# Performance work log

Measured on AMD Instinct MI355X. Metric: run time of the kernel, lower is better.

## Reference

```python
"""Hybrid diffusion / flow-matching backbone: 2 interleaved layers over latent tokens with a context prefix.

Inputs:
  x      (BATCH, SEQ, D_MODEL)      noisy latent tokens on a GRID_W-wide grid (row = t // GRID_W, col = t % GRID_W)
  c      (BATCH, D_MODEL)           per-sample conditioning vector (timestep + pooled condition)
  ctx    (BATCH, CTX_LEN, D_MODEL)  context tokens (no grid, no position)
  c_ctx  (D_MODEL,)                 learned conditioning vector used for context tokens
  plus stacked per-layer weights.
Output:
  (BATCH, SEQ, D_MODEL) latent stream after DEPTH layers.

Layer i uses token mixer (i mod 2): 0 = multi-head latent attention (low-rank KV, decoupled 2-D axial rotary key),
1 = windowed grouped-query attention (+-128 tokens, per-head sink logit, banded blocks). Every layer is followed by a
squared-ReLU MLP. Every sub-layer: adaLN (shift, scale, gate from SiLU(cond)) + sandwich RMSNorm.
Context tokens share all weights, use c_ctx for modulation, and read only context tokens; latent queries read all
context keys plus their latent keys in one softmax.
"""
import jax, jax.numpy as jnp
from jax import lax

D_MODEL = 2048
BATCH = 2
SEQ = 16384
DEPTH = 2

GRID_W = 64
CTX_LEN = 256
N_MIXERS = 2
D_FF = 4 * D_MODEL
ROPE_BASE = 10000.0
NORM_EPS = 1e-6
Q_BLOCK = 128
NEG_INF = -1e30

MLA_HEADS = 16
MLA_Q_LORA = 512
MLA_KV_LORA = 512
MLA_NOPE = 128
MLA_ROPE = 64
MLA_V = 128

SWA_HEADS = 32
SWA_KV_HEADS = 4
SWA_HEAD_DIM = 64
SWA_WINDOW = 128

N_MLA_LAYERS = (DEPTH + 1) // 2
N_SWA_LAYERS = DEPTH // 2


def rmsnorm(x, g):
    xf = x.astype(jnp.float32)
    y = xf * lax.rsqrt(jnp.mean(xf * xf, axis=-1, keepdims=True) + NORM_EPS)
    return (y * g.astype(jnp.float32)).astype(x.dtype)


def axial_angles(n_tokens, rot_dim):
    rows = n_tokens // GRID_W
    row = jnp.repeat(jnp.arange(rows, dtype=jnp.float32), GRID_W)
    col = jnp.tile(jnp.arange(GRID_W, dtype=jnp.float32), rows)
    n_freq = rot_dim // 4
    freqs = ROPE_BASE ** (-jnp.arange(n_freq, dtype=jnp.float32) / n_freq)
    return jnp.concatenate([row[:, None] * freqs, col[:, None] * freqs], axis=-1)


def apply_rope(x, cos, sin):
    half = x.shape[-1] // 2
    x1, x2 = x[..., :half], x[..., half:]
    return jnp.concatenate([x1 * cos - x2 * sin, x1 * sin + x2 * cos], axis=-1)


def mla_mixer(h_lat, h_ctx, w_in, g_qa, g_kva, w_qb, w_kvb, w_out, cos, sin, need_ctx):
    B, S, _ = h_lat.shape
    n_qk = MLA_NOPE + MLA_ROPE
    scale = n_qk ** -0.5

    def queries(q_a):
        q = (rmsnorm(q_a, g_qa) @ w_qb).reshape(q_a.shape[0], q_a.shape[1], MLA_HEADS, n_qk)
        return q[..., :MLA_NOPE], q[..., MLA_NOPE:]

    def keys_values(c_kv):
        kv = (rmsnorm(c_kv, g_kva) @ w_kvb).reshape(c_kv.shape[0], c_kv.shape[1], MLA_HEADS, MLA_NOPE + MLA_V)
        return kv[..., :MLA_NOPE], kv[..., MLA_NOPE:]

    def attend(qn, qr, kn, kr, v):
        s = jnp.einsum('bqhd,bkhd->bhqk', qn, kn) + jnp.einsum('bqhr,bkr->bhqk', qr, kr)
        p = jax.nn.softmax(s.astype(jnp.float32) * scale, axis=-1).astype(v.dtype)
        o = jnp.einsum('bhqk,bkhv->bqhv', p, v)
        return o.reshape(o.shape[0], o.shape[1], MLA_HEADS * MLA_V)

    p_l = h_lat @ w_in
    qn_l, qr_l = queries(p_l[..., :MLA_Q_LORA])
    qr_l = apply_rope(qr_l, cos[:, None], sin[:, None])
    kn_l, v_l = keys_values(p_l[..., MLA_Q_LORA:MLA_Q_LORA + MLA_KV_LORA])
    kr_l = apply_rope(p_l[..., MLA_Q_LORA + MLA_KV_LORA:], cos, sin)

    p_c = h_ctx @ (w_in if need_ctx else w_in[:, MLA_Q_LORA:])
    p_c_kv = p_c[..., p_c.shape[-1] - (MLA_KV_LORA + MLA_ROPE):]
    kn_c, v_c = keys_values(p_c_kv[..., :MLA_KV_LORA])
    kr_c = p_c_kv[..., MLA_KV_LORA:]

    kn_all = jnp.concatenate([kn_c, kn_l], axis=1)
    kr_all = jnp.concatenate([kr_c, kr_l], axis=1)
    v_all = jnp.concatenate([v_c, v_l], axis=1)

    def block(i):
        st = i * Q_BLOCK
        qn = lax.dynamic_slice_in_dim(qn_l, st, Q_BLOCK, axis=1)
        qr = lax.dynamic_slice_in_dim(qr_l, st, Q_BLOCK, axis=1)
        return attend(qn, qr, kn_all, kr_all, v_all)

    o_l = lax.map(block, jnp.arange(S // Q_BLOCK))
    o_l = jnp.moveaxis(o_l, 0, 1).reshape(B, S, MLA_HEADS * MLA_V)
    out_l = o_l @ w_out
    if need_ctx:
        qn_c, qr_c = queries(p_c[..., :MLA_Q_LORA])
        out_c = attend(qn_c, qr_c, kn_c, kr_c, v_c) @ w_out
    else:
        out_c = None
    return out_l, out_c


def swa_mixer(h_lat, h_ctx, w_qkv, sink, w_out, cos, sin, need_ctx):
    B, S, _ = h_lat.shape
    L = h_ctx.shape[1]
    G = SWA_HEADS // SWA_KV_HEADS
    dq = SWA_HEADS * SWA_HEAD_DIM
    dkv = SWA_KV_HEADS * SWA_HEAD_DIM
    scale = SWA_HEAD_DIM ** -0.5
    sink_g = sink.astype(jnp.float32).reshape(SWA_KV_HEADS, G)

    def attend(q, k, v, mask):
        s = jnp.einsum('bqkgd,bskd->bkgqs', q, k).astype(jnp.float32) * scale
        if mask is not None:
            s = jnp.where(mask, s, NEG_INF)
        sk = jnp.broadcast_to(sink_g[None, :, :, None, None], s.shape[:-1] + (1,))
        p = jax.nn.softmax(jnp.concatenate([s, sk], axis=-1), axis=-1)[..., :-1].astype(v.dtype)
        o = jnp.einsum('bkgqs,bskd->bqkgd', p, v)
        return o.reshape(o.shape[0], o.shape[1], dq)

    p_l = h_lat @ w_qkv
    q_l = apply_rope(p_l[..., :dq].reshape(B, S, SWA_KV_HEADS, G, SWA_HEAD_DIM), cos[:, None, None], sin[:, None, None])
    k_l = apply_rope(p_l[..., dq:dq + dkv].reshape(B, S, SWA_KV_HEADS, SWA_HEAD_DIM), cos[:, None], sin[:, None])
    v_l = p_l[..., dq + dkv:].reshape(B, S, SWA_KV_HEADS, SWA_HEAD_DIM)

    p_c = h_ctx @ (w_qkv if need_ctx else w_qkv[:, dq:])
    p_c_kv = p_c[..., p_c.shape[-1] - 2 * dkv:]
    k_c = p_c_kv[..., :dkv].reshape(B, L, SWA_KV_HEADS, SWA_HEAD_DIM)
    v_c = p_c_kv[..., dkv:].reshape(B, L, SWA_KV_HEADS, SWA_HEAD_DIM)

    pad = ((0, 0), (SWA_WINDOW, SWA_WINDOW), (0, 0), (0, 0))
    kp = jnp.pad(k_l, pad)
    vp = jnp.pad(v_l, pad)
    span = Q_BLOCK + 2 * SWA_WINDOW
    ctx_mask = jnp.ones((Q_BLOCK, L), dtype=bool)

    def block(i):
        st = i * Q_BLOCK
        q = lax.dynamic_slice_in_dim(q_l, st, Q_BLOCK, axis=1)
        kw = lax.dynamic_slice_in_dim(kp, st, span, axis=1)
        vw = lax.dynamic_slice_in_dim(vp, st, span, axis=1)
        qpos = st + jnp.arange(Q_BLOCK)
        kpos = st - SWA_WINDOW + jnp.arange(span)
        band = (jnp.abs(qpos[:, None] - kpos[None, :]) <= SWA_WINDOW) & (kpos >= 0)[None, :] & (kpos < S)[None, :]
        mask = jnp.concatenate([ctx_mask, band], axis=1)
        return attend(q, jnp.concatenate([k_c, kw], axis=1), jnp.concatenate([v_c, vw], axis=1), mask)

    o_l = lax.map(block, jnp.arange(S // Q_BLOCK))
    o_l = jnp.moveaxis(o_l, 0, 1).reshape(B, S, dq)
    out_l = o_l @ w_out
    if need_ctx:
        q_c = p_c[..., :dq].reshape(B, L, SWA_KV_HEADS, G, SWA_HEAD_DIM)
        out_c = attend(q_c, k_c, v_c, None) @ w_out
    else:
        out_c = None
    return out_l, out_c


def sq_relu_mlp(h, w_in, w_out):
    return jnp.square(jax.nn.relu(h @ w_in)) @ w_out


def _w(key, shape, fan_in, scale=1.0):
    return jax.random.normal(key, shape, jnp.float32) * (scale * fan_in ** -0.5)


def setup_inputs(seed: int = 0) -> dict:
    key = jax.random.key(seed)
    ks = jax.random.split(key, 20)
    D = D_MODEL
    return {
        'x': jax.random.normal(ks[0], (BATCH, SEQ, D), jnp.float32),
        'c': jax.random.normal(ks[1], (BATCH, D), jnp.float32),
        'ctx': jax.random.normal(ks[2], (BATCH, CTX_LEN, D), jnp.float32),
        'c_ctx': jax.random.normal(ks[3], (D,), jnp.float32),
        'w_mod': _w(ks[4], (DEPTH, D, 6 * D), D, 0.5),
        'b_mod': 0.02 * jax.random.normal(ks[5], (DEPTH, 6 * D), jnp.float32),
        'g_norm': 1.0 + 0.1 * jax.random.normal(ks[6], (DEPTH, 4, D), jnp.float32),
        'w_ff_in': _w(ks[7], (DEPTH, D, D_FF), D),
        'w_ff_out': _w(ks[8], (DEPTH, D_FF, D), D_FF),
        'mla_w_in': _w(ks[9], (N_MLA_LAYERS, D, MLA_Q_LORA + MLA_KV_LORA + MLA_ROPE), D),
        'mla_g_qa': 1.0 + 0.1 * jax.random.normal(ks[10], (N_MLA_LAYERS, MLA_Q_LORA), jnp.float32),
        'mla_g_kva': 1.0 + 0.1 * jax.random.normal(ks[11], (N_MLA_LAYERS, MLA_KV_LORA), jnp.float32),
        'mla_w_qb': _w(ks[12], (N_MLA_LAYERS, MLA_Q_LORA, MLA_HEADS * (MLA_NOPE + MLA_ROPE)), MLA_Q_LORA),
        'mla_w_kvb': _w(ks[13], (N_MLA_LAYERS, MLA_KV_LORA, MLA_HEADS * (MLA_NOPE + MLA_V)), MLA_KV_LORA),
        'mla_w_out': _w(ks[14], (N_MLA_LAYERS, MLA_HEADS * MLA_V, D), MLA_HEADS * MLA_V),
        'swa_w_qkv': _w(ks[15], (N_SWA_LAYERS, D, (SWA_HEADS + 2 * SWA_KV_HEADS) * SWA_HEAD_DIM), D),
        'swa_sink': 0.5 * jax.random.normal(ks[16], (N_SWA_LAYERS, SWA_HEADS), jnp.float32),
        'swa_w_out': _w(ks[17], (N_SWA_LAYERS, SWA_HEADS * SWA_HEAD_DIM, D), SWA_HEADS * SWA_HEAD_DIM),
    }


def reference(x, c, ctx, c_ctx, w_mod, b_mod, g_norm, w_ff_in, w_ff_out,
              mla_w_in, mla_g_qa, mla_g_kva, mla_w_qb, mla_w_kvb, mla_w_out,
              swa_w_qkv, swa_sink, swa_w_out):
    S = x.shape[1]
    ang_mla = axial_angles(S, MLA_ROPE)
    ang_swa = axial_angles(S, SWA_HEAD_DIM)
    cos_mla, sin_mla = jnp.cos(ang_mla).astype(x.dtype), jnp.sin(ang_mla).astype(x.dtype)
    cos_swa, sin_swa = jnp.cos(ang_swa).astype(x.dtype), jnp.sin(ang_swa).astype(x.dtype)

    s = ctx
    for i in range(DEPTH):
        need_ctx = i < DEPTH - 1
        mod_l = (jax.nn.silu(c) @ w_mod[i] + b_mod[i])[:, None, :]
        mod_c = jax.nn.silu(c_ctx) @ w_mod[i] + b_mod[i]
        sh_a, sc_a, gt_a, sh_f, sc_f, gt_f = jnp.split(mod_l, 6, axis=-1)
        csh_a, csc_a, cgt_a, csh_f, csc_f, cgt_f = jnp.split(mod_c, 6, axis=-1)

        h_l = rmsnorm(x, g_norm[i, 0]) * (1.0 + sc_a) + sh_a
        h_c = rmsnorm(s, g_norm[i, 0]) * (1.0 + csc_a) + csh_a
        j = i // N_MIXERS
        if i % N_MIXERS == 0:
            y_l, y_c = mla_mixer(h_l, h_c, mla_w_in[j], mla_g_qa[j], mla_g_kva[j], mla_w_qb[j],
                                 mla_w_kvb[j], mla_w_out[j], cos_mla, sin_mla, need_ctx)
        else:
            y_l, y_c = swa_mixer(h_l, h_c, swa_w_qkv[j], swa_sink[j], swa_w_out[j],
                                 cos_swa, sin_swa, need_ctx)
        x = x + gt_a * rmsnorm(y_l, g_norm[i, 1])

        f_l = rmsnorm(x, g_norm[i, 2]) * (1.0 + sc_f) + sh_f
        x = x + gt_f * rmsnorm(sq_relu_mlp(f_l, w_ff_in[i], w_ff_out[i]), g_norm[i, 3])

        if need_ctx:
            s = s + cgt_a * rmsnorm(y_c, g_norm[i, 1])
            f_c = rmsnorm(s, g_norm[i, 2]) * (1.0 + csc_f) + csh_f
            s = s + cgt_f * rmsnorm(sq_relu_mlp(f_c, w_ff_in[i], w_ff_out[i]), g_norm[i, 3])
    return x
```

## Files before the change

### kernel.hip

```cpp
#include <hip/hip_runtime.h>
#include <hip/hip_cooperative_groups.h>
#include <cstdio>
#include <cstdint>
namespace cg = cooperative_groups;

constexpr int DM = 2048, SEQ = 16384, CTXL = 256, TB = SEQ + CTXL  , NROW = 2 * TB  , DFF = 8192;
constexpr int NP1 = 1280  , NQ = 3072, NKV = 4096, NQKV = 2560;
constexpr float NORM_EPS = 1e-6f;
__device__ __forceinline__ int lane_id_v() { int l; asm volatile("v_mbcnt_lo_u32_b32 %0, -1, 0\n\tv_mbcnt_hi_u32_b32 %0, -1, %0" : "=v"(l)); return l; }
namespace pg8 {
#define PG8_LAS __attribute__((address_space(3)))
typedef unsigned short bf16_t;
typedef short bf16x8 __attribute__((ext_vector_type(8)));
typedef float f32x4 __attribute__((ext_vector_type(4)));
typedef unsigned u32x4 __attribute__((ext_vector_type(4)));
constexpr int BM = 256, BK = 64, HALF = 128, HTB = HALF * BK * 2  , STAGE_BYTES = 8 * HTB, NXCD = 8, WGM = 8;

__host__ __device__ __forceinline__ int lds_byte(int r, int c) { const int st = (r >> 4) * 2 + (c >> 5), rr = r & 15, cc = c & 31, ob = rr * 64 + cc * 2; return st * 1024 + (ob ^ (((ob >> 9) & 1) << 5)); }
__host__ __device__ __forceinline__ void stage_rc(int b, int& R, int& C) { const int st = b / 1024, sb = b % 1024, swz = sb ^ (((sb >> 9) & 1) << 5); R = (st >> 1) * 16 + swz / 64; C = (st & 1) * 32 + (swz % 64) / 2; }
__host__ __device__ __forceinline__ int perm32(int rho) { const int n = rho >> 4, i = rho & 15; return 8 * (i >> 2) + 4 * n + (i & 3); }

struct Unit { int pm, pn, kc; };
struct Gemm { const bf16_t* A; const bf16_t* Bt; int M, N, K, lda, ldb; };

struct StaticOrder {
    int nM, nN, nwg, G, c;
    __host__ __device__ void init(int M, int N, int G_, int c_) { nM = M / BM; nN = N / BM; nwg = nM * nN; G = G_; c = c_; }
    __host__ __device__ bool next(int i, Unit& u) const {
        const long L = (long)i * G + c; if (L >= nwg) return false;
        int wgid = (int)L; { const int q = nwg / NXCD, r = nwg % NXCD, xcd = wgid % NXCD, off = wgid / NXCD; wgid = (xcd < r ? xcd * (q + 1) : r * (q + 1) + (xcd - r) * q) + off; }
        const int nig = WGM * nN, gid = wgid / nig, fm = gid * WGM, gsz = (nM - fm) < WGM ? (nM - fm) : WGM;
        u.pm = fm + ((wgid % nig) % gsz); u.pn = (wgid % nig) / gsz; return true;
    }
    __device__ __forceinline__ void a_ready(const Unit&) const {}
    __device__ __forceinline__ void done(const Unit&) const {}
};


__device__ __forceinline__ unsigned cvt_pk_bf16(float lo, float hi) { unsigned r; asm volatile("v_cvt_pk_bf16_f32 %0, %1, %2" : "=v"(r) : "v"(lo), "v"(hi)); return r; }

struct RowSched {
    int nM, nN, nwg, G, c, skipctx;
    __device__ void init(int nM_, int nN_, int G_, int c_, int skipctx_) { nM = nM_; nN = nN_; nwg = nM * nN; G = G_; c = c_; skipctx = skipctx_; }
    __device__ bool next(int i, Unit& u) const {
        const long L = (long)i * G + c; if (L >= nwg) return false;
        int wgid = (int)L; { const int q = nwg / NXCD, r = nwg % NXCD, xcd = wgid % NXCD, off = wgid / NXCD; wgid = (xcd < r ? xcd * (q + 1) : r * (q + 1) + (xcd - r) * q) + off; }
        const int nig = WGM * nN, gid = wgid / nig, fm = gid * WGM, gsz = (nM - fm) < WGM ? (nM - fm) : WGM;
        int pm = fm + ((wgid % nig) % gsz); u.pn = (wgid % nig) / gsz;
        if (skipctx) pm += 1 + (pm >= 64 ? 1 : 0);
        u.pm = pm; u.kc = 0; return true;
    }
    __device__ __forceinline__ void a_ready(const Unit&) const {}
    __device__ __forceinline__ void done(const Unit&) const {}
};

struct CtxSplitSched {
    int nN, NKC, nwg, G, c;
    __device__ void init(int nN_, int NKC_, int G_, int c_) { nN = nN_; NKC = NKC_; nwg = 2 * nN * NKC; G = G_; c = c_; }
    __device__ bool next(int i, Unit& u) const {
        const long L = (long)i * G + c; if (L >= nwg) return false;
        const int l = (int)L, t = l / NKC; u.kc = l - t * NKC; u.pn = t % nN; u.pm = (t / nN) ? 65 : 0; return true;
    }
    __device__ __forceinline__ void a_ready(const Unit&) const {}
    __device__ __forceinline__ void done(const Unit&) const {}
};

template <int MODE> struct Epi {
    static constexpr bool PERM = true, AFTER_DRAIN = false;
    bf16_t* O; int ldc;
    float* ssq;
    const float* rssq;
    bf16_t* KR;
    const float* rtab; const float* ctab;
    float* part;
    __device__ __forceinline__ void operator()(const f32x4 (&acc)[2][2][4][2], const Unit& u, int wr, int wc, int fr, int fq) const {
        const int pm = u.pm, pn = u.pn;
        const bool isctx = (pm == 0) || (pm == 65);
        const int tbase = (pm > 65 ? pm - 66 : pm - 1) * 256;
#pragma unroll
        for (int ai = 0; ai < 2; ++ai)
#pragma unroll
            for (int m = 0; m < 4; ++m) {
                const int rt = ai * HALF + wr * 64 + m * 16 + fr;
                const int row = pm * BM + rt;
                const int t = tbase + rt;
                float rs = 1.f;
                if (MODE == 2 || MODE == 3) rs = __builtin_amdgcn_rsqf(rssq[row] * (1.0f / 512.0f) + 1e-6f);
                float sq = 0.f;
#pragma unroll
                for (int bj = 0; bj < 2; ++bj) {
                    const int col = pn * BM + bj * HALF + wc * 32 + 8 * fq;
                    f32x4 v0 = acc[ai][bj][m][0], v1 = acc[ai][bj][m][1];
                    if (MODE == 6) { float* pp = part + ((size_t)u.kc * 512 + (pm == 65 ? 256 : 0) + rt) * ldc + col; *(f32x4*)pp = v0; *(f32x4*)(pp + 4) = v1; continue; }
                    if (MODE == 2 || MODE == 3) { v0 = v0 * rs; v1 = v1 * rs; }
                    if (MODE == 0 || MODE == 1) sq += (v0[0] * v0[0] + v0[1] * v0[1]) + (v0[2] * v0[2] + v0[3] * v0[3]) + (v1[0] * v1[0] + v1[1] * v1[1]) + (v1[2] * v1[2] + v1[3] * v1[3]);
                    bool dorope = false; int i0 = 0;
                    if (MODE == 2) { const int hc = col % 192; dorope = (!isctx) && (hc >= 128); i0 = (hc - 128) >> 1; }
                    if (MODE == 5) { dorope = (!isctx) && (col < 2304); i0 = (col & 63) >> 1; }
                    if (MODE == 1) { dorope = (!isctx) && (pn == 4) && (col < 1088); i0 = (col - 1024) >> 1; }
                    if (MODE == 1 || MODE == 2 || MODE == 5) {
                        if (dorope) {
                            const float* tb = (i0 < 16) ? (rtab + ((t >> 6) * 16 + i0) * 2) : (ctab + ((t & 63) * 16 + (i0 - 16)) * 2);
                            const f32x4 c0 = *(const f32x4*)tb, c1 = *(const f32x4*)(tb + 4);
                            f32x4 w0, w1;
                            w0[0] = v0[0] * c0[0] - v0[1] * c0[1]; w0[1] = v0[0] * c0[1] + v0[1] * c0[0];
                            w0[2] = v0[2] * c0[2] - v0[3] * c0[3]; w0[3] = v0[2] * c0[3] + v0[3] * c0[2];
                            w1[0] = v1[0] * c1[0] - v1[1] * c1[1]; w1[1] = v1[0] * c1[1] + v1[1] * c1[0];
                            w1[2] = v1[2] * c1[2] - v1[3] * c1[3]; w1[3] = v1[2] * c1[3] + v1[3] * c1[2];
                            v0 = w0; v1 = w1;
                        }
                    }
                    if (MODE == 4) {
#pragma unroll
                        for (int e = 0; e < 4; ++e) { const float a = fmaxf(v0[e], 0.f), b = fmaxf(v1[e], 0.f); v0[e] = a * a; v1[e] = b * b; }
                    }
                    u32x4 w; w.x = cvt_pk_bf16(v0[0], v0[1]); w.y = cvt_pk_bf16(v0[2], v0[3]); w.z = cvt_pk_bf16(v1[0], v1[1]); w.w = cvt_pk_bf16(v1[2], v1[3]);
                    if (MODE == 1 && pn == 4) { if (col < 1088) *(u32x4*)(KR + (size_t)row * 64 + (col - 1024)) = w; }
                    else *(u32x4*)(O + (size_t)row * ldc + col) = w;
                }
                if (MODE == 0 || MODE == 1) {
                    if (MODE == 0 || pn < 4) {
                        sq += __shfl_xor(sq, 16); sq += __shfl_xor(sq, 32);
                        if (fq == 0) atomicAdd(ssq + (MODE == 1 ? (size_t)(pn >> 1) * NROW : (size_t)0) + row, sq);
                    }
                }
            }
    }
};

template <class Epi, class Sched, bool ALIGN_EPI = false, bool SP2 = false>
__device__ __forceinline__ void gemm_phase(PG8_LAS unsigned char* lds, const Gemm g, const Sched& S, const Epi& E, const int wave_) {
// ... 267 lines not shown
    RESC(alA); WAITV(); __syncthreads(); ROT();
  }
  SBAR(); SCORE(pB0, pB1, bc, NT - 1);
  finishSM(pA0, pA1, alA, l_reg, pa0, pa1, pa2, pa3); SBAR();
  pv_all<NCB>(o, vb0 + bp, pa0, pa1, pa2, pa3); partialSM(pB0, pB1, m_reg, alB, C, THRS);
  RESC(alB);
  finishSM(pB0, pB1, alB, l_reg, pa0, pa1, pa2, pa3); SBAR();
  pv_all<NCB>(o, vb0 + bc, pa0, pa1, pa2, pa3);
  l_reg += __builtin_amdgcn_exp2f(sinkl2 - m_reg * C);
  const int lane2 = lane_id_v(), r32e = lane2 & 31, hie = lane2 >> 5;
  if (hie == 0) li_l[r32e] = l_reg; asm volatile("s_waitcnt lgkmcnt(0)" ::: "memory");
  float rli[16];
#pragma unroll
  for (int r = 0; r < 16; ++r) rli[r] = __builtin_amdgcn_rcpf(li_l[crow(r, hie)]);
  bf16_t* Ow = Ob + (long)(wid * 32) * ldo;
#pragma unroll
  for (int r = 0; r < 16; ++r) { const int orow = crow(r, hie);
#pragma unroll
    for (int d0 = 0; d0 < NCB; ++d0) Ow[(long)orow * ldo + d0 * 32 + r32e] = (bf16_t)(cvtpk(o[d0][r] * rli[r], 0.f) & 0xffffu); }
  __syncthreads();
#undef TROW
#undef DMA
#undef WAITV
#undef SCORE
#undef RESC
#undef ROT
}
}

constexpr size_t MiB = 1u << 20;
constexpr size_t WS_MOD = 0;
constexpr size_t WS_SSQ = 512 * 1024;
constexpr size_t WS_ROPE = 1792 * 1024;
constexpr size_t CTL_ZERO_BYTES = 2 * MiB;
constexpr size_t WS_XC = 2 * MiB;
constexpr size_t WS_WIN = 8 * MiB, WS_WQB = 13 * MiB, WS_WKVB = 16 * MiB, WS_WOM = 20 * MiB, WS_WF1 = 28 * MiB, WS_WF2 = 92 * MiB, WS_WQKV = 156 * MiB, WS_WOS = 166 * MiB;
constexpr size_t WS_S1 = 176 * MiB;
constexpr size_t WS_S2 = 306 * MiB;
constexpr size_t WS_G = 436 * MiB;
constexpr size_t WS_Q = WS_G, WS_KV = WS_G + 196 * MiB, WS_KR = WS_G + 456 * MiB;
constexpr size_t WS_PART = WS_G + 520 * MiB;
constexpr size_t WS_END = WS_PART + 64 * MiB;
static_assert((size_t)NROW * 2048 * 2 == 130 * MiB && WS_SSQ + 8 * (size_t)NROW * 4 <= WS_ROPE && (size_t)NROW * NQ * 2 <= 196 * MiB && (size_t)NROW * NKV * 2 <= 260 * MiB, "ws map");

#define LAS __attribute__((address_space(3)))
typedef unsigned short bf16_t;
typedef float f32x4 __attribute__((ext_vector_type(4)));
typedef unsigned u32x4 __attribute__((ext_vector_type(4)));
typedef unsigned u32x2 __attribute__((ext_vector_type(2)));
constexpr int LDS_BYTES = 3 * 40960 + 2048 + 32768;
constexpr int N_PHASES = 17;
#ifndef PROBE_PH
#define PROBE_PH -1
#endif
#ifndef PROBE_PH2
#define PROBE_PH2 -1
#endif
#if PROBE_PH >= 0
#define rep_PROBE0 (rep_ != 0)
#define REP(k) for (int rep_ = 0; rep_ < ((((PROBE_PH) >> (k)) & 1) ? 2 : 1); ++rep_)
#define SSQP(i) (rep_ ? SSQ + 6 * NROW : SSQ + (i) * NROW)
#else
#define rep_PROBE0 false
#define REP(k)
#define SSQP(i) (SSQ + (i) * NROW)
#endif

struct Args { const float* in[18]; float* out; unsigned char* ws; int ph_lo, ph_hi; };

__device__ __forceinline__ float wave_sum(float v) {
#pragma unroll
  for (int o = 1; o < 64; o <<= 1) v += __shfl_xor(v, o);
  return v;
}
__device__ __forceinline__ unsigned pk2(float lo, float hi) { unsigned r; asm volatile("v_cvt_pk_bf16_f32 %0, %1, %2" : "=v"(r) : "v"(lo), "v"(hi)); return r; }

__device__ __forceinline__ int dest_row(int mode, int n) {
  if (mode == 1) { if (n < 1024) return n; const int j = n - 1024; return 1024 + (((j & 31) << 1) | (j >> 5)); }
  if (mode == 2) { const int h = n / 192, d = n - h * 192; if (d < 128) return n; const int j = d - 128; return h * 192 + 128 + (((j & 31) << 1) | (j >> 5)); }
  if (mode == 3) { if (n >= 2304) return n; const int d = n & 63; return (n & ~63) + (((d & 31) << 1) | (d >> 5)); }
  return n;
}
__device__ __forceinline__ void tr_item(const float* __restrict__ W, int K, int N, bf16_t* __restrict__ WT, const float* __restrict__ ks, int mode, LAS float* scr, int item, int lane) {
  const int nkb = K / 64, nb = item / nkb, kb = item - nb * nkb, k0 = 64 * kb, n0 = 32 * nb;
  float wv[32];
#pragma unroll
  for (int i = 0; i < 32; ++i) wv[i] = W[(size_t)(k0 + 2 * i + (lane >> 5)) * N + n0 + (lane & 31)];
  if (ks) {
#pragma unroll
    for (int i = 0; i < 32; ++i) wv[i] *= ks[k0 + 2 * i + (lane >> 5)];
  }
#pragma unroll
  for (int i = 0; i < 32; ++i) scr[(2 * i + (lane >> 5)) * 33 + (lane & 31)] = wv[i];
  asm volatile("s_waitcnt lgkmcnt(0)" ::: "memory");
  const int c = lane & 7;
#pragma unroll
  for (int j = 0; j < 4; ++j) { const int n = (lane >> 3) + 8 * j; const LAS float* s = scr + (8 * c) * 33 + n;
    u32x4 o; o.x = pk2(s[0 * 33], s[1 * 33]); o.y = pk2(s[2 * 33], s[3 * 33]); o.z = pk2(s[4 * 33], s[5 * 33]); o.w = pk2(s[6 * 33], s[7 * 33]);
    *(u32x4*)(WT + (size_t)dest_row(mode, n0 + n) * K + k0 + 8 * c) = o; }
  asm volatile("s_waitcnt lgkmcnt(0)" ::: "memory");
}

__device__ __forceinline__ float silu_f(float x) { return x / (1.f + __expf(-x)); }

constexpr int TT0 = 16 * 9, TT1 = 4 * 24, TT2 = 4 * 32, TT3 = 16 * 16, TT4 = 16 * 64, TT6 = 64 * 16, TT8 = 16 * 20, TT9 = 16 * 16;
constexpr int N_TILES = TT0 + TT1 + TT2 + TT3 + 2 * TT4 + 2 * TT6 + TT8 + TT9;
__device__ __forceinline__ void tr_tile(const float* __restrict__ W, int K, int N, bf16_t* __restrict__ WT, const float* __restrict__ ks, int mode, LAS unsigned char* lds, int tile, int tid) {
  constexpr int PITCH = 264;
  const int nnb = (N + 127) / 128, kb = tile / nnb, nb = tile - kb * nnb, k0 = kb * 128, n0 = nb * 128;
  const int c4 = (tid & 31) * 4, r0 = tid >> 5; const bool colok = (n0 + c4) < N;
  f32x4 v[8];
#pragma unroll
  for (int p = 0; p < 8; ++p) v[p] = colok ? *(const f32x4*)(W + (size_t)(k0 + r0 + 16 * p) * N + n0 + c4) : (f32x4){0.f, 0.f, 0.f, 0.f};
#pragma unroll
  for (int p = 0; p < 8; ++p) { const int r = r0 + 16 * p; f32x4 x = v[p]; if (ks) x = x * ks[k0 + r];
    u32x2 w; w.x = pk2(x[0], x[1]); w.y = pk2(x[2], x[3]); *(LAS u32x2*)(lds + r * PITCH + c4 * 2) = w; }
  __syncthreads();
#pragma unroll
  for (int p = 0; p < 4; ++p) { const int q = tid + 512 * p, c16 = q & 15, n = q >> 4;
    if (n0 + n < N) { const LAS unsigned short* s = (const LAS unsigned short*)(lds + (8 * c16) * PITCH + 2 * n);
      u32x4 o;
      o.x = (unsigned)s[0 * (PITCH / 2)] | ((unsigned)s[1 * (PITCH / 2)] << 16); o.y = (unsigned)s[2 * (PITCH / 2)] | ((unsigned)s[3 * (PITCH / 2)] << 16);
      o.z = (unsigned)s[4 * (PITCH / 2)] | ((unsigned)s[5 * (PITCH / 2)] << 16); o.w = (unsigned)s[6 * (PITCH / 2)] | ((unsigned)s[7 * (PITCH / 2)] << 16);
      *(u32x4*)(WT + (size_t)dest_row(mode, n0 + n) * K + k0 + 8 * c16) = o; } }
  __syncthreads();
}
__device__ __forceinline__ void tr_dispatch(const Args& a, int it, LAS unsigned char* lds, int tid) {
  unsigned char* ws = a.ws;
  int r = it; const float* W; int K, N, mode = 0; const float* ks = nullptr; bf16_t* dst;
  if (r < TT0) { W = a.in[9]; K = 2048; N = 1088; mode = 1; dst = (bf16_t*)(ws + WS_WIN); }
  else if ((r -= TT0) < TT1) { W = a.in[12]; K = 512; N = 3072; mode = 2; ks = a.in[10]; dst = (bf16_t*)(ws + WS_WQB); }
  else if ((r -= TT1) < TT2) { W = a.in[13]; K = 512; N = 4096; ks = a.in[11]; dst = (bf16_t*)(ws + WS_WKVB); }
  else if ((r -= TT2) < TT3) { W = a.in[14]; K = 2048; N = 2048; dst = (bf16_t*)(ws + WS_WOM); }
  else if ((r -= TT3) < 2 * TT4) { const int l = r / TT4; r -= l * TT4; W = a.in[7] + (size_t)l * 2048 * 8192; K = 2048; N = 8192; dst = (bf16_t*)(ws + WS_WF1) + (size_t)l * 2048 * 8192; }
  else if ((r -= 2 * TT4) < 2 * TT6) { const int l = r / TT6; r -= l * TT6; W = a.in[8] + (size_t)l * 2048 * 8192; K = 8192; N = 2048; dst = (bf16_t*)(ws + WS_WF2) + (size_t)l * 2048 * 8192; }
  else if ((r -= 2 * TT6) < TT8) { W = a.in[15]; K = 2048; N = 2560; mode = 3; dst = (bf16_t*)(ws + WS_WQKV); }
  else { r -= TT8; W = a.in[17]; K = 2048; N = 2048; dst = (bf16_t*)(ws + WS_WOS); }
  tr_tile(W, K, N, dst, ks, mode, lds, r, tid);
}

__device__ __forceinline__ void p0_prologue(const Args& a, LAS unsigned char* lds, int gw, int NGW, int wave, int lane, bool only_transposes) {
  unsigned char* ws = a.ws;
  { const int tid = wave * 64 + lane;
    for (int it = (int)blockIdx.x; it < N_TILES; it += (int)gridDim.x) tr_dispatch(a, it, lds, tid); }
  if (only_transposes) return;
  float* MOD = (float*)(ws + WS_MOD);
  for (int it = gw; it < 2 * 48 * 64; it += NGW) {
    const int kc = it & 63, cb = (it >> 6) % 48, l = it / (64 * 48);
    const int n0 = cb * 256 + lane * 4, k0 = kc * 32;
    const float* Wm = a.in[4] + (size_t)l * 2048 * 12288 + n0;
    f32x4 a0 = {0.f, 0.f, 0.f, 0.f}, a1 = a0, a2 = a0;
#pragma unroll 16
    for (int k = 0; k < 32; ++k) { const int kk = k0 + k;
      const float s0 = silu_f(a.in[1][kk]), s1 = silu_f(a.in[1][2048 + kk]), s2 = silu_f(a.in[3][kk]);
      const f32x4 w = *(const f32x4*)(Wm + (size_t)kk * 12288);
      a0 += w * s0; a1 += w * s1; a2 += w * s2; }
    if (kc == 0) { const f32x4 b = *(const f32x4*)(a.in[5] + l * 12288 + n0); a0 += b; a1 += b; a2 += b; }
    float* mo = MOD + (size_t)(l * 3) * 12288 + n0;
#pragma unroll
    for (int e = 0; e < 4; ++e) { atomicAdd(mo + e, a0[e]); atomicAdd(mo + 12288 + e, a1[e]); atomicAdd(mo + 2 * 12288 + e, a2[e]); }
  }
  float* tab = (float*)(ws + WS_ROPE);
  for (int e = gw * 64 + lane; e < 320 * 16; e += NGW * 64) {
    const int i = e & 15, pos = e >> 4; const float p = (float)(pos < 256 ? pos : pos - 256);
    const float freq = exp2f(-(float)i * 0.8304820237218406f); const float ang = p * freq;
    tab[e * 2] = cosf(ang); tab[e * 2 + 1] = sinf(ang);
  }
}

__device__ __forceinline__ f32x4 ldf4(const float* base, unsigned boff) { return *(const f32x4*)((const char*)base + boff); }
__device__ __forceinline__ void stf4(float* base, unsigned boff, f32x4 v) { *(f32x4*)((char*)base + boff) = v; }
template <bool UPD, bool DOH, int NKC>
__device__ __forceinline__ void norm_rows(const int row0, const int nrows, const float* xin_lat, const float* xin_ctx, float* xout_lat, float* xout_ctx, const bf16_t* Y, const float* ssq,
    const float* gA, const float* gateM, const float* gB, const float* scM, const float* shM, bf16_t* H, int lane, const float* part) {
  const int b = row0 / TB, rb = row0 - b * TB; const bool isctx = rb < CTXL;
  const int v = isctx ? 2 : b;
  const size_t xoff = isctx ? (size_t)(b * CTXL + rb) * DM : (size_t)(b * SEQ + rb - CTXL) * DM;
  const float* xin = (isctx ? xin_ctx : xin_lat) + xoff;
  float* xout = UPD ? ((isctx ? xout_ctx : xout_lat) + xoff) : nullptr;
  const int lane_ = lane_id_v();
  const unsigned lo = (unsigned)lane_ * 16u, lo2 = (unsigned)lane_ * 8u;
  f32x4 GA[8], GB[8], SH[8];
#pragma unroll
  for (int j = 0; j < 8; ++j) { const unsigned o = lo + 1024u * j;
    if (UPD) GA[j] = ldf4(gateM + v * 12288, o) * ldf4(gA, o);
    if (DOH) { GB[j] = ldf4(gB, o) * (ldf4(scM + v * 12288, o) + 1.0f); SH[j] = ldf4(shM + v * 12288, o); } }
  f32x4 xn[8]; u32x2 yn[8];
#pragma unroll
  for (int j = 0; j < 8; ++j) { xn[j] = ldf4(xin, lo + 1024u * j); if (UPD && !(NKC > 0 && isctx)) yn[j] = *(const u32x2*)((const char*)(Y + (size_t)row0 * DM) + lo2 + 512u * j); }
  for (int rr = 0; rr < nrows; ++rr) {
    const int row = row0 + rr;
    f32x4 x[8]; u32x2 yc[8];
#pragma unroll
    for (int j = 0; j < 8; ++j) { x[j] = xn[j]; if (UPD) yc[j] = yn[j]; }
    if (rr + 1 < nrows) { const float* xr = xin + (size_t)(rr + 1) * DM;
#pragma unroll
      for (int j = 0; j < 8; ++j) { xn[j] = ldf4(xr, lo + 1024u * j); if (UPD && !(NKC > 0 && isctx)) yn[j] = *(const u32x2*)((const char*)(Y + (size_t)(row + 1) * DM) + lo2 + 512u * j); } }
    if (UPD && NKC > 0 && isctx) {
      f32x4 y[8]; float ys = 0.f; const float* pr = part + (size_t)(b * CTXL + rb + rr) * DM;
#pragma unroll
      for (int j = 0; j < 8; ++j) y[j] = ldf4(pr, lo + 1024u * j);
#pragma unroll 1
      for (int k = 1; k < NKC; ++k) { pr += (size_t)512 * DM;
#pragma unroll
        for (int j = 0; j < 8; ++j) y[j] += ldf4(pr, lo + 1024u * j); }
#pragma unroll
      for (int j = 0; j < 8; ++j) ys += (y[j][0] * y[j][0] + y[j][1] * y[j][1]) + (y[j][2] * y[j][2] + y[j][3] * y[j][3]);
      const float rinv = __builtin_amdgcn_rsqf(wave_sum(ys) * (1.0f / 2048.0f) + NORM_EPS);
      float* xo = xout + (size_t)rr * DM;
#pragma unroll
      for (int j = 0; j < 8; ++j) { x[j] += GA[j] * (y[j] * rinv); stf4(xo, lo + 1024u * j, x[j]); }
    } else if (UPD) {
      const float rinv = __builtin_amdgcn_rsqf(ssq[row] * (1.0f / 2048.0f) + NORM_EPS);
      float* xo = xout + (size_t)rr * DM;
#pragma unroll
      for (int j = 0; j < 8; ++j) { const u32x2 yb = yc[j];
        f32x4 y; y[0] = __uint_as_float(yb.x << 16); y[1] = __uint_as_float(yb.x & 0xffff0000u); y[2] = __uint_as_float(yb.y << 16); y[3] = __uint_as_float(yb.y & 0xffff0000u);
        x[j] += GA[j] * (y * rinv);
        stf4(xo, lo + 1024u * j, x[j]); }
    }
    if (DOH) {
      float ss = 0.f;
#pragma unroll
      for (int j = 0; j < 8; ++j) ss += (x[j][0] * x[j][0] + x[j][1] * x[j][1]) + (x[j][2] * x[j][2] + x[j][3] * x[j][3]);
      const float r = __builtin_amdgcn_rsqf(wave_sum(ss) * (1.0f / 2048.0f) + NORM_EPS);
      bf16_t* hr = H + (size_t)row * DM;
#pragma unroll
      for (int j = 0; j < 8; ++j) { const f32x4 h = x[j] * r * GB[j] + SH[j]; u32x2 w; w.x = pk2(h[0], h[1]); w.y = pk2(h[2], h[3]);
        *(u32x2*)((char*)hr + lo2 + 512u * j) = w; }
    }
  }
}
template <bool UPD, bool DOH, int NKC = 0>
__device__ __forceinline__ void norm_phase(const float* xin_lat, const float* xin_ctx, float* xout_lat, float* xout_ctx, const bf16_t* Y, const float* ssq,
    const float* gA, const float* gateM, const float* gB, const float* scM, const float* shM, bf16_t* H, bool skipctx, int gw, int NGW, int lane, const float* part = nullptr) {
  for (int ch = gw; ch < 2 * SEQ / 16; ch += NGW) { const int b = ch / (SEQ / 16), row0 = b * TB + CTXL + (ch - b * (SEQ / 16)) * 16;
    norm_rows<UPD, DOH, 0>(row0, 16, xin_lat, xin_ctx, xout_lat, xout_ctx, Y, ssq, gA, gateM, gB, scM, shM, H, lane, part); }
  if (!skipctx)
    for (int r = gw; r < 2 * CTXL; r += NGW) { const int b = r / CTXL, row0 = b * TB + (r - b * CTXL);
      norm_rows<UPD, DOH, NKC>(row0, 1, xin_lat, xin_ctx, xout_lat, xout_ctx, Y, ssq, gA, gateM, gB, scM, shM, H, lane, part); }
}

__global__ void __launch_bounds__(512, 2) mk_fwd(Args a) {
  extern __shared__ __attribute__((aligned(16))) unsigned char lds[];
  cg::grid_group grid = cg::this_grid();
  const int wave = __builtin_amdgcn_readfirstlane(threadIdx.x >> 6);
  const int G = gridDim.x, c = blockIdx.x, gw = c * 8 + wave, NGW = G * 8;
  LAS unsigned char* ldsL = (LAS unsigned char*)lds;
  unsigned char* ws = a.ws;
  const int lo = a.ph_lo, hi = a.ph_hi;
#define IN(k) (lo <= (k) && (k) < hi)
  unsigned* barw = (unsigned*)(ws + CTL_ZERO_BYTES - 256); unsigned bar_epoch = 0;
#define OWN_BAR() do { __builtin_amdgcn_fence(__ATOMIC_RELEASE, "workgroup"); __builtin_amdgcn_s_barrier(); bar_epoch += (unsigned)G; \
    if (wave == 0) { if (lane_id_v() == 0) { __builtin_amdgcn_fence(__ATOMIC_ACQUIRE, "workgroup"); __builtin_amdgcn_fence(__ATOMIC_RELEASE, "agent"); \
      __hip_atomic_fetch_add(barw, 1u, __ATOMIC_RELAXED, __HIP_MEMORY_SCOPE_AGENT); \
      while (__hip_atomic_load(barw, __ATOMIC_RELAXED, __HIP_MEMORY_SCOPE_AGENT) < bar_epoch) __builtin_amdgcn_s_sleep(1); \
      __builtin_amdgcn_fence(__ATOMIC_ACQUIRE, "agent"); __builtin_amdgcn_fence(__ATOMIC_RELEASE, "workgroup"); } } \
    __builtin_amdgcn_s_barrier(); __builtin_amdgcn_fence(__ATOMIC_ACQUIRE, "workgroup"); } while (0)
#define OWN_BAR_NF() do { __builtin_amdgcn_s_barrier(); bar_epoch += (unsigned)G; \
    if (wave == 0) { if (lane_id_v() == 0) { \
      __hip_atomic_fetch_add(barw, 1u, __ATOMIC_RELAXED, __HIP_MEMORY_SCOPE_AGENT); \
      while (__hip_atomic_load(barw, __ATOMIC_RELAXED, __HIP_MEMORY_SCOPE_AGENT) < bar_epoch) __builtin_amdgcn_s_sleep(1); } } \
    __builtin_amdgcn_s_barrier(); } while (0)
#define SEAM(k) do { if (IN(k) && IN((k) + 1)) { if ((k) == 0) grid.sync(); else { OWN_BAR(); if ((PROBE_PH >> 20) & 1) OWN_BAR(); if ((PROBE_PH >> 21) & 1) OWN_BAR_NF(); } } } while (0)
  float* MOD = (float*)(ws + WS_MOD); float* SSQ = (float*)(ws + WS_SSQ);
  const float* RT = (const float*)(ws + WS_ROPE); const float* CT = RT + 256 * 16 * 2;
  float* XC = (float*)(ws + WS_XC); float* PART = (float*)(ws + WS_PART);
  bf16_t* S1 = (bf16_t*)(ws + WS_S1); bf16_t* S2 = (bf16_t*)(ws + WS_S2);
  bf16_t* Qb = (bf16_t*)(ws + WS_Q); bf16_t* KVb = (bf16_t*)(ws + WS_KV); bf16_t* KRb = (bf16_t*)(ws + WS_KR); bf16_t* Gb = (bf16_t*)(ws + WS_G);
  const float* gn = a.in[6];
#define MODP(l, chunk) (MOD + (size_t)(l) * 3 * 12288 + (chunk) * 2048)
#define RUN_GEMM(MODE, Ap, lda_, Bp, N_, K_, skip, ...) do { pg8::Gemm g{Ap, Bp, NROW, N_, K_, lda_, K_}; pg8::RowSched S; S.init((skip) ? 128 : 130, (N_) / 256, G, c, (skip) ? 1 : 0); \
    pg8::Epi<MODE> E{__VA_ARGS__}; pg8::gemm_phase<pg8::Epi<MODE>, pg8::RowSched, true, true>(ldsL, g, S, E, wave); } while (0)
#define RUN_CTX_SPLIT(Ap, Bp, K_, NKC_) do { pg8::Gemm g{Ap, Bp, NROW, 2048, (K_) / (NKC_), K_, K_}; pg8::CtxSplitSched S; S.init(8, NKC_, G, c); \
    pg8::Epi<6> E{nullptr, 2048, nullptr, nullptr, nullptr, RT, CT, PART}; pg8::gemm_phase<pg8::Epi<6>, pg8::CtxSplitSched, true, true>(ldsL, g, S, E, wave); } while (0)

  if (IN(0)) { REP(0) p0_prologue(a, ldsL, gw, NGW, wave, lane_id_v(), rep_PROBE0); __syncthreads(); } SEAM(0);
  if (IN(1)) REP(1) norm_phase<false, true>(a.in[0], a.in[2], nullptr, nullptr, nullptr, nullptr, nullptr, nullptr, gn + 0 * 2048, MODP(0, 1), MODP(0, 0), S1, false, gw, NGW, lane_id_v());
  SEAM(1);
  if (IN(2)) REP(2) RUN_GEMM(1, S1, 2048, (const bf16_t*)(ws + WS_WIN), NP1, 2048, false, S2, NP1, SSQP(0), nullptr, KRb, RT, CT);
  SEAM(2);
  if (IN(3)) REP(3) {
    RUN_GEMM(2, S2, NP1, (const bf16_t*)(ws + WS_WQB), NQ, 512, false, Qb, NQ, nullptr, SSQ, nullptr, RT, CT);
    RUN_GEMM(3, S2 + 512, NP1, (const bf16_t*)(ws + WS_WKVB), NKV, 512, false, KVb, NKV, nullptr, SSQ + NROW, nullptr, RT, CT);
  }
  SEAM(3);
  if (IN(4)) REP(4) {
    const float SC = 0.07216878364870322f, Cc = SC * 1.4426950408889634f, THRS = 8.f / SC;
    for (int r = 0;; ++r) {
      const int u = c + r * G; if (u >= 2080) break;
      int b, h, rowq, NT;
      if (u < 2048) { int pair, qb; if (G == 256) { pair = (c & 7) * 4 + (r >> 1); qb = (c >> 3) + 32 * (r & 1); } else { pair = u >> 6; qb = u & 63; }
        b = pair >> 4; h = pair & 15; rowq = b * TB + CTXL + qb * 256; NT = TB / 64; }
      else { const int p = u - 2048; b = p >> 4; h = p & 15; rowq = b * TB; NT = CTXL / 64; }
      att::attn_unit<128, 128, false>(Qb + (size_t)rowq * NQ + h * 192, NQ, KVb + h * 256, NKV, KRb, 64, KVb + h * 256 + 128, NKV, S1 + (size_t)rowq * DM + h * 128, DM,
                                      NT, NT, b * TB, 0, 0, 0, Cc, THRS, -INFINITY, (char*)lds, ldsL, wave);
    }
  }
  SEAM(4);
  if (IN(5)) REP(5) { RUN_GEMM(0, S1, 2048, (const bf16_t*)(ws + WS_WOM), 2048, 2048, true, S2, 2048, SSQP(2), nullptr, nullptr, RT, CT);
    RUN_CTX_SPLIT(S1, (const bf16_t*)(ws + WS_WOM), 2048, 8); }
  SEAM(5);
  if (IN(6)) norm_phase<true, true, 8>(a.in[0], a.in[2], a.out, XC, S2, SSQ + 2 * NROW, gn + 1 * 2048, MODP(0, 2), gn + 2 * 2048, MODP(0, 4), MODP(0, 3), S1, false, gw, NGW, lane_id_v(), PART);
  SEAM(6);
  if (IN(7)) REP(7) RUN_GEMM(4, S1, 2048, (const bf16_t*)(ws + WS_WF1), DFF, 2048, false, Gb, DFF, nullptr, nullptr, nullptr, RT, CT);
  SEAM(7);
  if (IN(8)) REP(8) { RUN_GEMM(0, Gb, DFF, (const bf16_t*)(ws + WS_WF2), 2048, DFF, true, S2, 2048, SSQP(3), nullptr, nullptr, RT, CT);
    RUN_CTX_SPLIT(Gb, (const bf16_t*)(ws + WS_WF2), DFF, 16); }
  SEAM(8);
  if (IN(9)) norm_phase<true, true, 16>(a.out, XC, a.out, XC, S2, SSQ + 3 * NROW, gn + 3 * 2048, MODP(0, 5), gn + 4 * 2048, MODP(1, 1), MODP(1, 0), S1, false, gw, NGW, lane_id_v(), PART);
  SEAM(9);
  if (IN(10)) REP(10) RUN_GEMM(5, S1, 2048, (const bf16_t*)(ws + WS_WQKV), NQKV, 2048, false, Gb, NQKV, nullptr, nullptr, nullptr, RT, CT);
  SEAM(10);
  if (IN(11)) REP(11) {
    const float SC = 0.125f, Cc = SC * 1.4426950408889634f, THRS = 8.f / SC;
    for (int u = c; u < 4096; u += G) {
      const int pair = u >> 6, qb = u & 63, b = pair >> 5, h = pair & 31, kvh = h >> 3, t0 = qb * 256;
      int tstart = t0 - 128, nwin = 8;
      if (t0 == 0) { tstart = 0; nwin = 6; }
      if (t0 == SEQ - 256) nwin = 6;
      const int rowq = b * TB + CTXL + t0;
      att::attn_unit<0, 64, true>(Gb + (size_t)rowq * NQKV + h * 64, NQKV, nullptr, 0, Gb + 2048 + kvh * 64, NQKV, Gb + 2304 + kvh * 64, NQKV, S1 + (size_t)rowq * DM + h * 64, DM,
                                  4 + nwin, 4, b * TB, b * TB + CTXL + tstart, t0, tstart, Cc, THRS, a.in[16][h] * 1.4426950408889634f, (char*)lds, ldsL, wave);
    }
  }
  SEAM(11);
  if (IN(12)) REP(12) RUN_GEMM(0, S1, 2048, (const bf16_t*)(ws + WS_WOS), 2048, 2048, true, S2, 2048, SSQP(4), nullptr, nullptr, RT, CT);
  SEAM(12);
  if (IN(13)) norm_phase<true, true>(a.out, XC, a.out, XC, S2, SSQ + 4 * NROW, gn + 5 * 2048, MODP(1, 2), gn + 6 * 2048, MODP(1, 4), MODP(1, 3), S1, true, gw, NGW, lane_id_v());
  SEAM(13);
  if (IN(14)) REP(14) RUN_GEMM(4, S1, 2048, (const bf16_t*)(ws + WS_WF1) + (size_t)2048 * 8192, DFF, 2048, true, Gb, DFF, nullptr, nullptr, nullptr, RT, CT);
  SEAM(14);
  if (IN(15)) REP(15) RUN_GEMM(0, Gb, DFF, (const bf16_t*)(ws + WS_WF2) + (size_t)2048 * 8192, 2048, DFF, true, S2, 2048, SSQP(5), nullptr, nullptr, RT, CT);
  SEAM(15);
  if (IN(16)) norm_phase<true, false>(a.out, XC, a.out, XC, S2, SSQ + 5 * NROW, gn + 7 * 2048, MODP(1, 5), nullptr, nullptr, nullptr, nullptr, true, gw, NGW, lane_id_v());
#undef IN
#undef SEAM
}

extern "C" void kernel_launch(void* const* d_in, const int* in_sizes, int n_in, void* d_out, int out_size, void* d_ws, size_t ws_size, hipStream_t stream) {
  static int grid = 0;
  if (grid == 0) {
    if (n_in != 18 || out_size != 2 * SEQ * DM || ws_size < WS_END) { fprintf(stderr, "kernel_launch: unexpected shapes: n_in %d out %d ws %zu (need %zu)\n", n_in, out_size, ws_size, (size_t)WS_END); grid = -1; return; }
    int dev = 0, cus = 0, per_cu = 0;
    hipGetDevice(&dev); hipDeviceGetAttribute(&cus, hipDeviceAttributeMultiprocessorCount, dev);
    if (hipFuncSetAttribute((const void*)mk_fwd, hipFuncAttributeMaxDynamicSharedMemorySize, LDS_BYTES) != hipSuccess) { fprintf(stderr, "kernel_launch: hipFuncSetAttribute failed\n"); grid = -1; return; }
    if (hipOccupancyMaxActiveBlocksPerMultiprocessor(&per_cu, (const void*)mk_fwd, 512, LDS_BYTES) != hipSuccess || per_cu < 1) { fprintf(stderr, "kernel_launch: occupancy query gave %d\n", per_cu); per_cu = 1; }
    (void)hipGetLastError();
    grid = cus * per_cu;
    fprintf(stderr, "kernel_launch: grid %d (cus %d x %d)\n", grid, cus, per_cu);
  }
  if (grid < 0) return;
  hipMemsetAsync((char*)d_ws, 0, CTL_ZERO_BYTES, stream);
  Args a{};
  for (int i = 0; i < 18; ++i) a.in[i] = (const float*)d_in[i];
// ... 6 lines not shown
```

Before: 12.01 ms.

## Switch weight transpose to per-wave items and reverse row order for FF2 GEMM

Replaces the workgroup-wide 128x128 LDS transpose tiles with per-wave 64x32 transpose items, each using a private LDS scratch slice and indexed by global wave. This removes the workgroup barriers inside the prologue transpose and gives it finer load balance. It also reverses M-tile order for GEMMs with K=DFF, presumably so those tiles follow the rows the preceding phase touched last and hit in cache. The new transpose item order is k-major rather than n-major, which changes its read and write locality, and a probe-only barrier variant is removed.

```diff
diff --git a/kernel.hip b/kernel.hip
--- a/kernel.hip
+++ b/kernel.hip
@@ -40,13 +40,14 @@
 __device__ __forceinline__ unsigned cvt_pk_bf16(float lo, float hi) { unsigned r; asm volatile("v_cvt_pk_bf16_f32 %0, %1, %2" : "=v"(r) : "v"(lo), "v"(hi)); return r; }
 
 struct RowSched {
-    int nM, nN, nwg, G, c, skipctx;
-    __device__ void init(int nM_, int nN_, int G_, int c_, int skipctx_) { nM = nM_; nN = nN_; nwg = nM * nN; G = G_; c = c_; skipctx = skipctx_; }
+    int nM, nN, nwg, G, c, skipctx, rev;
+    __device__ void init(int nM_, int nN_, int G_, int c_, int skipctx_, int rev_ = 0) { nM = nM_; nN = nN_; nwg = nM * nN; G = G_; c = c_; skipctx = skipctx_; rev = rev_; }
     __device__ bool next(int i, Unit& u) const {
         const long L = (long)i * G + c; if (L >= nwg) return false;
         int wgid = (int)L; { const int q = nwg / NXCD, r = nwg % NXCD, xcd = wgid % NXCD, off = wgid / NXCD; wgid = (xcd < r ? xcd * (q + 1) : r * (q + 1) + (xcd - r) * q) + off; }
         const int nig = WGM * nN, gid = wgid / nig, fm = gid * WGM, gsz = (nM - fm) < WGM ? (nM - fm) : WGM;
         int pm = fm + ((wgid % nig) % gsz); u.pn = (wgid % nig) / gsz;
+        if (rev) pm = nM - 1 - pm;
         if (skipctx) pm += 1 + (pm >= 64 ? 1 : 0);
         u.pm = pm; u.kc = 0; return true;
     }
@@ -480,7 +481,7 @@
   return n;
 }
 __device__ __forceinline__ void tr_item(const float* __restrict__ W, int K, int N, bf16_t* __restrict__ WT, const float* __restrict__ ks, int mode, LAS float* scr, int item, int lane) {
-  const int nkb = K / 64, nb = item / nkb, kb = item - nb * nkb, k0 = 64 * kb, n0 = 32 * nb;
+  const int nblk = N / 32, kb = item / nblk, nb = item - kb * nblk, k0 = 64 * kb, n0 = 32 * nb;
   float wv[32];
 #pragma unroll
   for (int i = 0; i < 32; ++i) wv[i] = W[(size_t)(k0 + 2 * i + (lane >> 5)) * N + n0 + (lane & 31)];
@@ -501,46 +502,26 @@
 
 __device__ __forceinline__ float silu_f(float x) { return x / (1.f + __expf(-x)); }
 
-constexpr int TT0 = 16 * 9, TT1 = 4 * 24, TT2 = 4 * 32, TT3 = 16 * 16, TT4 = 16 * 64, TT6 = 64 * 16, TT8 = 16 * 20, TT9 = 16 * 16;
-constexpr int N_TILES = TT0 + TT1 + TT2 + TT3 + 2 * TT4 + 2 * TT6 + TT8 + TT9;
-__device__ __forceinline__ void tr_tile(const float* __restrict__ W, int K, int N, bf16_t* __restrict__ WT, const float* __restrict__ ks, int mode, LAS unsigned char* lds, int tile, int tid) {
-  constexpr int PITCH = 264;
-  const int nnb = (N + 127) / 128, kb = tile / nnb, nb = tile - kb * nnb, k0 = kb * 128, n0 = nb * 128;
-  const int c4 = (tid & 31) * 4, r0 = tid >> 5; const bool colok = (n0 + c4) < N;
-  f32x4 v[8];
-#pragma unroll
-  for (int p = 0; p < 8; ++p) v[p] = colok ? *(const f32x4*)(W + (size_t)(k0 + r0 + 16 * p) * N + n0 + c4) : (f32x4){0.f, 0.f, 0.f, 0.f};
-#pragma unroll
-  for (int p = 0; p < 8; ++p) { const int r = r0 + 16 * p; f32x4 x = v[p]; if (ks) x = x * ks[k0 + r];
-    u32x2 w; w.x = pk2(x[0], x[1]); w.y = pk2(x[2], x[3]); *(LAS u32x2*)(lds + r * PITCH + c4 * 2) = w; }
-  __syncthreads();
-#pragma unroll
-  for (int p = 0; p < 4; ++p) { const int q = tid + 512 * p, c16 = q & 15, n = q >> 4;
-    if (n0 + n < N) { const LAS unsigned short* s = (const LAS unsigned short*)(lds + (8 * c16) * PITCH + 2 * n);
-      u32x4 o;
-      o.x = (unsigned)s[0 * (PITCH / 2)] | ((unsigned)s[1 * (PITCH / 2)] << 16); o.y = (unsigned)s[2 * (PITCH / 2)] | ((unsigned)s[3 * (PITCH / 2)] << 16);
-      o.z = (unsigned)s[4 * (PITCH / 2)] | ((unsigned)s[5 * (PITCH / 2)] << 16); o.w = (unsigned)s[6 * (PITCH / 2)] | ((unsigned)s[7 * (PITCH / 2)] << 16);
-      *(u32x4*)(WT + (size_t)dest_row(mode, n0 + n) * K + k0 + 8 * c16) = o; } }
-  __syncthreads();
-}
-__device__ __forceinline__ void tr_dispatch(const Args& a, int it, LAS unsigned char* lds, int tid) {
+constexpr int TI0 = 32 * 34, TI1 = 8 * 96, TI2 = 8 * 128, TI3 = 32 * 64, TI4 = 32 * 256, TI6 = 128 * 64, TI8 = 32 * 80, TI9 = 32 * 64;
+constexpr int N_EARLY = TI0 + TI1 + TI2, N_LATE = TI3 + 2 * TI4 + 2 * TI6 + TI8 + TI9;
+__device__ __forceinline__ void tr_dispatch(const Args& a, int it  , LAS float* scr, int lane) {
   unsigned char* ws = a.ws;
   int r = it; const float* W; int K, N, mode = 0; const float* ks = nullptr; bf16_t* dst;
-  if (r < TT0) { W = a.in[9]; K = 2048; N = 1088; mode = 1; dst = (bf16_t*)(ws + WS_WIN); }
-  else if ((r -= TT0) < TT1) { W = a.in[12]; K = 512; N = 3072; mode = 2; ks = a.in[10]; dst = (bf16_t*)(ws + WS_WQB); }
-  else if ((r -= TT1) < TT2) { W = a.in[13]; K = 512; N = 4096; ks = a.in[11]; dst = (bf16_t*)(ws + WS_WKVB); }
-  else if ((r -= TT2) < TT3) { W = a.in[14]; K = 2048; N = 2048; dst = (bf16_t*)(ws + WS_WOM); }
-  else if ((r -= TT3) < 2 * TT4) { const int l = r / TT4; r -= l * TT4; W = a.in[7] + (size_t)l * 2048 * 8192; K = 2048; N = 8192; dst = (bf16_t*)(ws + WS_WF1) + (size_t)l * 2048 * 8192; }
-  else if ((r -= 2 * TT4) < 2 * TT6) { const int l = r / TT6; r -= l * TT6; W = a.in[8] + (size_t)l * 2048 * 8192; K = 8192; N = 2048; dst = (bf16_t*)(ws + WS_WF2) + (size_t)l * 2048 * 8192; }
-  else if ((r -= 2 * TT6) < TT8) { W = a.in[15]; K = 2048; N = 2560; mode = 3; dst = (bf16_t*)(ws + WS_WQKV); }
-  else { r -= TT8; W = a.in[17]; K = 2048; N = 2048; dst = (bf16_t*)(ws + WS_WOS); }
-  tr_tile(W, K, N, dst, ks, mode, lds, r, tid);
+  if (r < TI0) { W = a.in[9]; K = 2048; N = 1088; mode = 1; dst = (bf16_t*)(ws + WS_WIN); }
+  else if ((r -= TI0) < TI1) { W = a.in[12]; K = 512; N = 3072; mode = 2; ks = a.in[10]; dst = (bf16_t*)(ws + WS_WQB); }
+  else if ((r -= TI1) < TI2) { W = a.in[13]; K = 512; N = 4096; ks = a.in[11]; dst = (bf16_t*)(ws + WS_WKVB); }
+  else if ((r -= TI2) < TI3) { W = a.in[14]; K = 2048; N = 2048; dst = (bf16_t*)(ws + WS_WOM); }
+  else if ((r -= TI3) < 2 * TI4) { const int l = r / TI4; r -= l * TI4; W = a.in[7] + (size_t)l * 2048 * 8192; K = 2048; N = 8192; dst = (bf16_t*)(ws + WS_WF1) + (size_t)l * 2048 * 8192; }
+  else if ((r -= 2 * TI4) < 2 * TI6) { const int l = r / TI6; r -= l * TI6; W = a.in[8] + (size_t)l * 2048 * 8192; K = 8192; N = 2048; dst = (bf16_t*)(ws + WS_WF2) + (size_t)l * 2048 * 8192; }
+  else if ((r -= 2 * TI6) < TI8) { W = a.in[15]; K = 2048; N = 2560; mode = 3; dst = (bf16_t*)(ws + WS_WQKV); }
+  else { r -= TI8; W = a.in[17]; K = 2048; N = 2048; dst = (bf16_t*)(ws + WS_WOS); }
+  tr_item(W, K, N, dst, ks, mode, scr, r, lane);
 }
 
 __device__ __forceinline__ void p0_prologue(const Args& a, LAS unsigned char* lds, int gw, int NGW, int wave, int lane, bool only_transposes) {
   unsigned char* ws = a.ws;
-  { const int tid = wave * 64 + lane;
-    for (int it = (int)blockIdx.x; it < N_TILES; it += (int)gridDim.x) tr_dispatch(a, it, lds, tid); }
+  LAS float* scr = (LAS float*)(lds + wave * 16384);
+  for (int it = gw; it < N_EARLY + N_LATE; it += NGW) tr_dispatch(a, it, scr, lane);
   if (only_transposes) return;
   float* MOD = (float*)(ws + WS_MOD);
   for (int it = gw; it < 2 * 48 * 64; it += NGW) {
@@ -655,12 +636,7 @@
       while (__hip_atomic_load(barw, __ATOMIC_RELAXED, __HIP_MEMORY_SCOPE_AGENT) < bar_epoch) __builtin_amdgcn_s_sleep(1); \
       __builtin_amdgcn_fence(__ATOMIC_ACQUIRE, "agent"); __builtin_amdgcn_fence(__ATOMIC_RELEASE, "workgroup"); } } \
     __builtin_amdgcn_s_barrier(); __builtin_amdgcn_fence(__ATOMIC_ACQUIRE, "workgroup"); } while (0)
-#define OWN_BAR_NF() do { __builtin_amdgcn_s_barrier(); bar_epoch += (unsigned)G; \
-    if (wave == 0) { if (lane_id_v() == 0) { \
-      __hip_atomic_fetch_add(barw, 1u, __ATOMIC_RELAXED, __HIP_MEMORY_SCOPE_AGENT); \
-      while (__hip_atomic_load(barw, __ATOMIC_RELAXED, __HIP_MEMORY_SCOPE_AGENT) < bar_epoch) __builtin_amdgcn_s_sleep(1); } } \
-    __builtin_amdgcn_s_barrier(); } while (0)
-#define SEAM(k) do { if (IN(k) && IN((k) + 1)) { if ((k) == 0) grid.sync(); else { OWN_BAR(); if ((PROBE_PH >> 20) & 1) OWN_BAR(); if ((PROBE_PH >> 21) & 1) OWN_BAR_NF(); } } } while (0)
+#define SEAM(k) do { if (IN(k) && IN((k) + 1)) { if ((k) == 0) grid.sync(); else { OWN_BAR(); if ((PROBE_PH >> 20) & 1) OWN_BAR(); } } } while (0)
   float* MOD = (float*)(ws + WS_MOD); float* SSQ = (float*)(ws + WS_SSQ);
   const float* RT = (const float*)(ws + WS_ROPE); const float* CT = RT + 256 * 16 * 2;
   float* XC = (float*)(ws + WS_XC); float* PART = (float*)(ws + WS_PART);
@@ -668,7 +644,7 @@
   bf16_t* Qb = (bf16_t*)(ws + WS_Q); bf16_t* KVb = (bf16_t*)(ws + WS_KV); bf16_t* KRb = (bf16_t*)(ws + WS_KR); bf16_t* Gb = (bf16_t*)(ws + WS_G);
   const float* gn = a.in[6];
 #define MODP(l, chunk) (MOD + (size_t)(l) * 3 * 12288 + (chunk) * 2048)
-#define RUN_GEMM(MODE, Ap, lda_, Bp, N_, K_, skip, ...) do { pg8::Gemm g{Ap, Bp, NROW, N_, K_, lda_, K_}; pg8::RowSched S; S.init((skip) ? 128 : 130, (N_) / 256, G, c, (skip) ? 1 : 0); \
+#define RUN_GEMM(MODE, Ap, lda_, Bp, N_, K_, skip, ...) do { pg8::Gemm g{Ap, Bp, NROW, N_, K_, lda_, K_}; pg8::RowSched S; S.init((skip) ? 128 : 130, (N_) / 256, G, c, (skip) ? 1 : 0, (K_) == DFF ? 1 : 0); \
     pg8::Epi<MODE> E{__VA_ARGS__}; pg8::gemm_phase<pg8::Epi<MODE>, pg8::RowSched, true, true>(ldsL, g, S, E, wave); } while (0)
 #define RUN_CTX_SPLIT(Ap, Bp, K_, NKC_) do { pg8::Gemm g{Ap, Bp, NROW, 2048, (K_) / (NKC_), K_, K_}; pg8::CtxSplitSched S; S.init(8, NKC_, G, c); \
     pg8::Epi<6> E{nullptr, 2048, nullptr, nullptr, nullptr, RT, CT, PART}; pg8::gemm_phase<pg8::Epi<6>, pg8::CtxSplitSched, true, true>(ldsL, g, S, E, wave); } while (0)
```

After: 12.00 ms. About the same (-0.1%).
